# Optimization experiments

Hardware: AMD Instinct MI355X
Metric: run time of the kernel (lower is better)

Reference implementation:

```python
import math
import jax, jax.numpy as jnp
from jax import lax
import numpy as np

D_MODEL = 2048
BATCH = 4
SEQ = 8192
DEPTH = 1
DEC_BATCH = 32
DEC_SEQ = 64
PAST_LEN = 2048

CHUNK = 64
D_ATTN = D_MODEL // 2
D_HG = D_MODEL - D_ATTN
HEAD_DIM = 128
N_HEADS = D_ATTN // HEAD_DIM
N_KV = 2
GROUP = N_HEADS // N_KV
WINDOW = 128
N_WIN_CHUNKS = WINDOW // CHUNK
NUM_BUCKETS = 32
MAX_DISTANCE = 128
HG_DK = 128
HG_DV = 128
HG_HEADS = D_HG // HG_DV
HG_BLOCK = 16
D_FF = 5632
PLE_DIM = 256
EPS = 1e-6
NEG_INF = -1e30
IN_SPLITS = (D_ATTN, N_KV * HEAD_DIM, N_KV * HEAD_DIM, HG_HEADS * HG_DK, HG_HEADS * HG_DK, HG_HEADS * HG_DV, HG_HEADS * HG_DV)
D_IN = sum(IN_SPLITS)
IN_OFFSETS = tuple(int(o) for o in np.cumsum(IN_SPLITS)[:-1])


def rms_norm(x, gain):
    xf = x.astype(jnp.float32)
    y = xf * lax.rsqrt(jnp.mean(xf * xf, axis=-1, keepdims=True) + EPS)
    return (y * gain.astype(jnp.float32)).astype(x.dtype)


def swiglu_half_step(x, pre, post, w_gate, w_up, w_down):
    h = rms_norm(x, pre)
    y = (jax.nn.silu(h @ w_gate) * (h @ w_up)) @ w_down
    return x + 0.5 * rms_norm(y, post)


def t5_bucket(rel):
    half = NUM_BUCKETS // 2
    max_exact = half // 2
    n = jnp.abs(rel)
    nf = jnp.maximum(n, 1).astype(jnp.float32)
    large = max_exact + (jnp.log(nf / max_exact) / math.log(MAX_DISTANCE / max_exact) * (half - max_exact)).astype(jnp.int32)
    large = jnp.minimum(large, half - 1)
    return jnp.where(rel > 0, half, 0) + jnp.where(n < max_exact, n, large)


def rel_bias(table, n_q, n_k, offset):
    rel = jnp.arange(n_k)[None, :] - offset - jnp.arange(n_q)[:, None]
    return jnp.transpose(table[t5_bucket(rel)], (2, 0, 1)).astype(jnp.float32)


def attend(q, k, v, bias, sinks, key_mask=None):
    b, n, lq = q.shape[:3]
    lk = k.shape[2]
    qg = q.reshape(b, n, lq, N_KV, GROUP, HEAD_DIM)
    s = jnp.einsum('bnqkgd,bnskd->bnkgqs', qg, k).astype(jnp.float32) * (HEAD_DIM ** -0.5)
    s = s + bias.reshape(N_KV, GROUP, lq, lk)
    if key_mask is not None:
        s = jnp.where(key_mask[None, :, None, None, None, :], s, NEG_INF)
    sink = sinks.astype(jnp.float32).reshape(N_KV, GROUP, 1, 1)
    m = jnp.maximum(jnp.max(s, axis=-1, keepdims=True), sink)
    e = jnp.exp(s - m)
    p = e / (jnp.sum(e, axis=-1, keepdims=True) + jnp.exp(sink - m))
    o = jnp.einsum('bnkgqs,bnskd->bnqkgd', p.astype(v.dtype), v)
    return o.reshape(b, n, lq, N_HEADS * HEAD_DIM)


def swa_prompt(q, k, v, table, sinks):
    b, t = q.shape[:2]
    nc = t // CHUNK
    lk = (N_WIN_CHUNKS + 1) * CHUNK
    qb = q.reshape(b, nc, CHUNK, N_HEADS, HEAD_DIM)

    def band(a):
        ap = jnp.pad(a, ((0, 0), (WINDOW, 0), (0, 0), (0, 0))).reshape(b, nc + N_WIN_CHUNKS, CHUNK, N_KV, HEAD_DIM)
        return jnp.concatenate([ap[:, j:j + nc] for j in range(N_WIN_CHUNKS + 1)], axis=2)

    key_pos = jnp.arange(nc)[:, None] * CHUNK - WINDOW + jnp.arange(lk)[None, :]
    o = attend(qb, band(k), band(v), rel_bias(table, CHUNK, lk, WINDOW), sinks, key_pos >= 0)
    return o.reshape(b, t, N_HEADS * HEAD_DIM)


def swa_sample(q, k, v, k_cache, v_cache, table, sinks):
    b, t = q.shape[:2]
    wc = k_cache.shape[1]
    k_all = jnp.concatenate([k_cache.astype(k.dtype), k], axis=1)
    v_all = jnp.concatenate([v_cache.astype(v.dtype), v], axis=1)
    o = attend(q[:, None], k_all[:, None], v_all[:, None], rel_bias(table, t, wc + t, wc), sinks)
    return o.reshape(b, t, N_HEADS * HEAD_DIM), k_all[:, t:], v_all[:, t:]


def hgrn2_mixer(q, f_logit, i, g, lb, norm_gain, s0):
    b, t = q.shape[:2]
    f32 = jnp.float32
    lbf = lb.astype(f32)
    f = lbf + (1.0 - lbf) * jax.nn.sigmoid(f_logit.astype(f32))
    n_blk = -(-t // HG_BLOCK)
    pad = n_blk * HG_BLOCK - t

    def blocks(a, d):
        a = jnp.pad(a.astype(f32), ((0, 0), (0, pad), (0, 0))).reshape(b, n_blk, HG_BLOCK, HG_HEADS, d)
        return jnp.transpose(a, (1, 0, 3, 2, 4))

    qb = blocks(q, HG_DK)
    log_f = blocks(jnp.log(f), HG_DK)
    kb = blocks(1.0 - f, HG_DK)
    ib = blocks(i, HG_DV)
    cum = jnp.cumsum(log_f, axis=3)
    q_dec = qb * jnp.exp(cum)
    k_inv = kb * jnp.exp(-cum)
    k_end = kb * jnp.exp(cum[:, :, :, -1:, :] - cum)
    blk_decay = jnp.exp(cum[:, :, :, -1, :])
    causal = jnp.tril(jnp.ones((HG_BLOCK, HG_BLOCK), dtype=bool))
    a = jnp.where(causal, jnp.einsum('nbhtk,nbhsk->nbhts', q_dec, k_inv), 0.0)
    intra = jnp.einsum('nbhts,nbhsv->nbhtv', a, ib)

    def step(state, xs):
        q_d, k_e, iv, dec = xs
        out = jnp.einsum('bhtk,bhkv->bhtv', q_d, state)
        state = dec[..., None] * state + jnp.einsum('bhtk,bhtv->bhkv', k_e, iv)
        return state, out

    s_final, inter = lax.scan(step, s0.astype(f32), (q_dec, k_end, ib, blk_decay))
    o = jnp.transpose(intra + inter, (1, 0, 3, 2, 4)).reshape(b, n_blk * HG_BLOCK, HG_HEADS, HG_DV)[:, :t]
    o = rms_norm(o, norm_gain) * jax.nn.silu(g.astype(f32).reshape(b, t, HG_HEADS, HG_DV))
    return o.reshape(b, t, D_HG).astype(q.dtype), s_final.astype(s0.dtype)


def trunk_layer(x, p, lb, lp, table, s0, kv_cache):
    x = swiglu_half_step(x, lp['ffn1_pre'], lp['ffn1_post'], lp['ffn1_w_gate'], lp['ffn1_w_up'], lp['ffn1_w_down'])
    b, t = x.shape[:2]
    z = rms_norm(x, lp['mix_pre']) @ lp['w_in']
    qa, ka, va, qh, fh, ih, gh = jnp.split(z, IN_OFFSETS, axis=-1)
    qa = qa.reshape(b, t, N_HEADS, HEAD_DIM)
    ka = ka.reshape(b, t, N_KV, HEAD_DIM)
    va = va.reshape(b, t, N_KV, HEAD_DIM)
    if kv_cache is None:
        attn = swa_prompt(qa, ka, va, table, lp['attn_sinks'])
        keep = min(WINDOW, t)
        k_new, v_new = ka[:, t - keep:], va[:, t - keep:]
    else:
        attn, k_new, v_new = swa_sample(qa, ka, va, kv_cache[0], kv_cache[1], table, lp['attn_sinks'])
    rec, s_new = hgrn2_mixer(qh, fh, ih, gh, lb, lp['hgrn_norm'], s0)
    mix = jnp.concatenate([attn, rec], axis=-1) @ lp['w_out']
    x = x + rms_norm(mix, lp['mix_post'])
    x = swiglu_half_step(x, lp['ffn2_pre'], lp['ffn2_post'], lp['ffn2_w_gate'], lp['ffn2_w_up'], lp['ffn2_w_down'])
    h = rms_norm(x, lp['ple_pre'])
    y = jax.nn.sigmoid(h @ lp['w_ple_gate']) * (p @ lp['w_ple_proj'])
    x = x + rms_norm(y, lp['ple_post'])
    return x, k_new, v_new, s_new


def setup_inputs(seed: int = 0) -> dict:
    key = jax.random.key(seed)
    ks = jax.random.split(key, 32)
    f32 = jnp.float32

    def nrm(k, shape, scale):
        return jax.random.normal(k, shape, f32) * scale

    def gain(k, shape):
        return 1.0 + 0.05 * jax.random.normal(k, shape, f32)

    wc = min(WINDOW, PAST_LEN)
    return {
        'x_prompt': nrm(ks[0], (BATCH, SEQ, D_MODEL), 1.0),
        'x_sample': nrm(ks[1], (DEC_BATCH, DEC_SEQ, D_MODEL), 1.0),
        'cache_attn_k': nrm(ks[2], (DEPTH, DEC_BATCH, wc, N_KV, HEAD_DIM), 1.0),
        'cache_attn_v': nrm(ks[3], (DEPTH, DEC_BATCH, wc, N_KV, HEAD_DIM), 1.0),
        'state_hgrn': nrm(ks[4], (DEPTH, DEC_BATCH, HG_HEADS, HG_DK, HG_DV), 0.1),
        'p_prompt': nrm(ks[5], (DEPTH, BATCH, SEQ, PLE_DIM), 1.0),
        'p_sample': nrm(ks[6], (DEPTH, DEC_BATCH, DEC_SEQ, PLE_DIM), 1.0),
        'rel_bias_table': nrm(ks[7], (NUM_BUCKETS, N_HEADS), 0.5),
        'ffn1_pre': gain(ks[8], (DEPTH, D_MODEL)),
        'ffn1_post': gain(ks[9], (DEPTH, D_MODEL)),
        'ffn1_w_gate': nrm(ks[10], (DEPTH, D_MODEL, D_FF), D_MODEL ** -0.5),
        'ffn1_w_up': nrm(ks[11], (DEPTH, D_MODEL, D_FF), D_MODEL ** -0.5),
        'ffn1_w_down': nrm(ks[12], (DEPTH, D_FF, D_MODEL), D_FF ** -0.5),
        'mix_pre': gain(ks[13], (DEPTH, D_MODEL)),
        'mix_post': gain(ks[14], (DEPTH, D_MODEL)),
        'w_in': nrm(ks[15], (DEPTH, D_MODEL, D_IN), D_MODEL ** -0.5),
        'w_out': nrm(ks[16], (DEPTH, D_MODEL, D_MODEL), D_MODEL ** -0.5),
        'attn_sinks': nrm(ks[17], (DEPTH, N_HEADS), 0.5),
        'hgrn_lb_logits': nrm(ks[18], (DEPTH + 1, D_HG), 0.5),
        'hgrn_norm': gain(ks[19], (DEPTH, HG_DV)),
        'ffn2_pre': gain(ks[20], (DEPTH, D_MODEL)),
        'ffn2_post': gain(ks[21], (DEPTH, D_MODEL)),
        'ffn2_w_gate': nrm(ks[22], (DEPTH, D_MODEL, D_FF), D_MODEL ** -0.5),
        'ffn2_w_up': nrm(ks[23], (DEPTH, D_MODEL, D_FF), D_MODEL ** -0.5),
        'ffn2_w_down': nrm(ks[24], (DEPTH, D_FF, D_MODEL), D_FF ** -0.5),
        'ple_pre': gain(ks[25], (DEPTH, D_MODEL)),
        'ple_post': gain(ks[26], (DEPTH, D_MODEL)),
        'w_ple_gate': nrm(ks[27], (DEPTH, D_MODEL, D_MODEL), D_MODEL ** -0.5),
        'w_ple_proj': nrm(ks[28], (DEPTH, PLE_DIM, D_MODEL), PLE_DIM ** -0.5),
    }


def reference(x_prompt, x_sample, cache_attn_k, cache_attn_v, state_hgrn, p_prompt, p_sample,
              rel_bias_table, ffn1_pre, ffn1_post, ffn1_w_gate, ffn1_w_up, ffn1_w_down,
              mix_pre, mix_post, w_in, w_out, attn_sinks, hgrn_lb_logits, hgrn_norm,
              ffn2_pre, ffn2_post, ffn2_w_gate, ffn2_w_up, ffn2_w_down,
              ple_pre, ple_post, w_ple_gate, w_ple_proj):
    lower_bounds = jnp.cumsum(jax.nn.softmax(hgrn_lb_logits.astype(jnp.float32), axis=0), axis=0)
    yp, ys = x_prompt, x_sample
    kp_l, vp_l, sp_l, ks_l, vs_l, ss_l = [], [], [], [], [], []
    for l in range(DEPTH):
        lp = {
            'ffn1_pre': ffn1_pre[l], 'ffn1_post': ffn1_post[l], 'ffn1_w_gate': ffn1_w_gate[l],
            'ffn1_w_up': ffn1_w_up[l], 'ffn1_w_down': ffn1_w_down[l],
            'mix_pre': mix_pre[l], 'mix_post': mix_post[l], 'w_in': w_in[l], 'w_out': w_out[l],
            'attn_sinks': attn_sinks[l], 'hgrn_norm': hgrn_norm[l],
            'ffn2_pre': ffn2_pre[l], 'ffn2_post': ffn2_post[l], 'ffn2_w_gate': ffn2_w_gate[l],
            'ffn2_w_up': ffn2_w_up[l], 'ffn2_w_down': ffn2_w_down[l],
            'ple_pre': ple_pre[l], 'ple_post': ple_post[l], 'w_ple_gate': w_ple_gate[l], 'w_ple_proj': w_ple_proj[l],
        }
        s0_prompt = jnp.zeros((yp.shape[0], HG_HEADS, HG_DK, HG_DV), state_hgrn.dtype)
        yp, kp, vp, sp = trunk_layer(yp, p_prompt[l], lower_bounds[l], lp, rel_bias_table, s0_prompt, None)
        ys, kn, vn, sn = trunk_layer(ys, p_sample[l], lower_bounds[l], lp, rel_bias_table, state_hgrn[l],
                                     (cache_attn_k[l], cache_attn_v[l]))
        kp_l.append(kp); vp_l.append(vp); sp_l.append(sp)
        ks_l.append(kn); vs_l.append(vn); ss_l.append(sn)
    return (yp, ys, jnp.stack(kp_l), jnp.stack(vp_l), jnp.stack(sp_l), jnp.stack(ks_l), jnp.stack(vs_l), jnp.stack(ss_l))
```

## Files before the change

### kernel.hip

```cpp
#include <hip/hip_runtime.h>
#include <hip/hip_cooperative_groups.h>
#include <cstdio>
#include <cstdint>
namespace cg = cooperative_groups;
namespace pg8 {
#define PG8_LAS __attribute__((address_space(3)))
typedef unsigned short bf16_t;
typedef short bf16x8 __attribute__((ext_vector_type(8)));
typedef float f32x4 __attribute__((ext_vector_type(4)));
typedef unsigned u32x4 __attribute__((ext_vector_type(4)));
constexpr int BM = 256, BK = 64, HALF = 128, HTB = HALF * BK * 2  , STAGE_BYTES = 8 * HTB, NXCD = 8, WGM = 8;

__host__ __device__ __forceinline__ int lds_byte(int r, int c) { const int st = (r >> 4) * 2 + (c >> 5), rr = r & 15, cc = c & 31, ob = rr * 64 + cc * 2; return st * 1024 + (ob ^ (((ob >> 9) & 1) << 5)); }
__host__ __device__ __forceinline__ void stage_rc(int b, int& R, int& C) { const int st = b / 1024, sb = b % 1024, swz = sb ^ (((sb >> 9) & 1) << 5); R = (st >> 1) * 16 + swz / 64; C = (st & 1) * 32 + (swz % 64) / 2; }
__host__ __device__ __forceinline__ int perm32(int rho) { const int n = rho >> 4, i = rho & 15; return 8 * (i >> 2) + 4 * n + (i & 3); }

struct Unit { int pm, pn; };
struct Gemm { const bf16_t* A; const bf16_t* Bt; int M, N, K; int ld = 0; };

struct StaticOrder {
    int nM, nN, nwg, G, c;
    __host__ __device__ void init(int M, int N, int G_, int c_) { nM = M / BM; nN = N / BM; nwg = nM * nN; G = G_; c = c_; }
    __host__ __device__ bool next(int i, Unit& u) const {
        const long L = (long)i * G + c; if (L >= nwg) return false;
        int wgid = (int)L; { const int q = nwg / NXCD, r = nwg % NXCD, xcd = wgid % NXCD, off = wgid / NXCD; wgid = (xcd < r ? xcd * (q + 1) : r * (q + 1) + (xcd - r) * q) + off; }
        const int nig = WGM * nN, gid = wgid / nig, fm = gid * WGM, gsz = (nM - fm) < WGM ? (nM - fm) : WGM;
        u.pm = fm + ((wgid % nig) % gsz); u.pn = (wgid % nig) / gsz; return true;
    }
    __device__ __forceinline__ void a_ready(const Unit&) const {}
    __device__ __forceinline__ void done(const Unit&) const {}
};

template <int I0, int I1> struct RangeOrder : StaticOrder {
    __host__ __device__ bool next(int i, Unit& u) const { return (i + I0 < I1) && StaticOrder::next(i + I0, u); }
};
typedef __bf16 bf16x2_cv __attribute__((ext_vector_type(2)));
typedef float f32x2_cv __attribute__((ext_vector_type(2)));
__device__ __forceinline__ unsigned cvt_pk_bf16(float lo, float hi) { const f32x2_cv v = {lo, hi}; return __builtin_bit_cast(unsigned, __builtin_convertvector(v, bf16x2_cv)); }
__device__ __forceinline__ float bf_lo(unsigned u) { return __uint_as_float(u << 16); }
__device__ __forceinline__ float bf_hi(unsigned u) { return __uint_as_float(u & 0xffff0000u); }
__device__ __forceinline__ float sigmoidf_(float x) { return __builtin_amdgcn_rcpf(1.0f + __expf(-x)); }
__device__ __forceinline__ float siluf_(float x) { return x * sigmoidf_(x); }

struct EpiBf16 {
    static constexpr bool PERM = true, AFTER_DRAIN = false;
    bf16_t* O; int ldc; bool nt = false;
    __device__ __forceinline__ void operator()(const f32x4 (&acc)[2][2][4][2], const Unit& u, int wr, int wc, int fr, int fq) const {
        const int row0 = u.pm * BM + wr * 64 + fr, col0 = u.pn * BM + wc * 32 + 8 * fq;
#pragma unroll
        for (int ai = 0; ai < 2; ++ai)
#pragma unroll
            for (int m = 0; m < 4; ++m) { bf16_t* rowp = O + (size_t)(row0 + ai * HALF + m * 16) * ldc + col0;
#pragma unroll
                for (int bj = 0; bj < 2; ++bj) { const f32x4 v0 = acc[ai][bj][m][0], v1 = acc[ai][bj][m][1];
                    u32x4 w; w.x = cvt_pk_bf16(v0[0], v0[1]); w.y = cvt_pk_bf16(v0[2], v0[3]); w.z = cvt_pk_bf16(v1[0], v1[1]); w.w = cvt_pk_bf16(v1[2], v1[3]);
                    if (nt) __builtin_nontemporal_store(w, (u32x4*)(rowp + bj * HALF)); else *(u32x4*)(rowp + bj * HALF) = w; } }
    }
};
struct EpiF32Tile {
    static constexpr bool PERM = true, AFTER_DRAIN = false;
    float* P;
    __device__ __forceinline__ void operator()(const f32x4 (&acc)[2][2][4][2], const Unit&, int wr, int wc, int fr, int fq) const {
        const int row0 = wr * 64 + fr, col0 = wc * 32 + 8 * fq;
#pragma unroll
        for (int ai = 0; ai < 2; ++ai)
#pragma unroll
            for (int m = 0; m < 4; ++m) { float* rowp = P + (size_t)(row0 + ai * HALF + m * 16) * 256 + col0;
#pragma unroll
                for (int bj = 0; bj < 2; ++bj) { *(f32x4*)(rowp + bj * HALF) = acc[ai][bj][m][0]; *(f32x4*)(rowp + bj * HALF + 4) = acc[ai][bj][m][1]; } }
    }
};
struct EpiSwiGLU {
    static constexpr bool PERM = true, AFTER_DRAIN = false;
    bf16_t* O; int ldc;
    __device__ __forceinline__ void operator()(const f32x4 (&acc)[2][2][4][2], const Unit& u, int wr, int wc, int fr, int fq) const {
        const int row0 = u.pm * BM + wr * 64 + fr, col0 = u.pn * HALF + wc * 32 + 8 * fq;
#pragma unroll
        for (int ai = 0; ai < 2; ++ai)
#pragma unroll
// ... 298 lines not shown
    }
    {
        u32x4* ke = (u32x4*)(R + R_KE + k0 * 64);
#pragma unroll
        for (int e = 0; e < 2; ++e) {
            unsigned kep[16];
#pragma unroll
            for (int t2 = 0; t2 < 16; ++t2) kep[t2] = cvt_pk_bf16((e ? bf_hi(omp[2 * t2]) : bf_lo(omp[2 * t2])) * __expf(cum[e] - cv[2 * t2][e]), (e ? bf_hi(omp[2 * t2 + 1]) : bf_lo(omp[2 * t2 + 1])) * __expf(cum[e] - cv[2 * t2 + 1][e]));
#pragma unroll
            for (int q4 = 0; q4 < 4; ++q4) { ke[4 * e + q4] = (u32x4){kep[4 * q4], kep[4 * q4 + 1], kep[4 * q4 + 2], kep[4 * q4 + 3]}; }
        }
        float2 dd; dd.x = __expf(cum[0]); dd.y = __expf(cum[1]); *(float2*)(R + R_DEC + k0 * 4) = dd;
    }
    LDS_WAIT();
#pragma unroll
    for (int tb = 0; tb < 2; ++tb)
#pragma unroll
        for (int kk = 0; kk < 4; ++kk) {
            const u32x2 lo = *(const LAS u32x2*)(Xs + (16 * tb + c16) * 132 + 32 * kk + 4 * g), hi = *(const LAS u32x2*)(Xs + (16 * tb + c16) * 132 + 32 * kk + 16 + 4 * g);
            *(u32x4*)(R + R_QD + ((tb * 4 + kk) * 64 + lane) * 16) = (u32x4){lo.x, lo.y, hi.x, hi.y};
        }
    LDS_WAIT();
#pragma unroll
    for (int t = 0; t < 32; ++t) {
        const float q0 = bf_lo(qraw[t]), q1 = bf_hi(qraw[t]);
        *(LAS unsigned*)(Xs + t * 132 + k0) = cvt_pk_bf16(q0 * __expf(cv[t][0] - cv[15][0]), q1 * __expf(cv[t][1] - cv[15][1]));
    }
    LDS_WAIT();
    f32x4 a00 = {0.f, 0.f, 0.f, 0.f}, a10 = a00, a11 = a00;
#pragma unroll
    for (int kk = 0; kk < 4; ++kk) {
        bf16x8 qf[2], kf[2];
#pragma unroll
        for (int b = 0; b < 2; ++b) {
            const u32x2 qlo = *(const LAS u32x2*)(Xs + (16 * b + c16) * 132 + 32 * kk + 4 * g), qhi = *(const LAS u32x2*)(Xs + (16 * b + c16) * 132 + 32 * kk + 16 + 4 * g);
            const u32x2 klo = *(const LAS u32x2*)(Ys + (16 * b + c16) * 132 + 32 * kk + 4 * g), khi = *(const LAS u32x2*)(Ys + (16 * b + c16) * 132 + 32 * kk + 16 + 4 * g);
            qf[b] = __builtin_bit_cast(bf16x8, ((u32x4){qlo.x, qlo.y, qhi.x, qhi.y})); kf[b] = __builtin_bit_cast(bf16x8, ((u32x4){klo.x, klo.y, khi.x, khi.y}));
        }
        a00 = __builtin_amdgcn_mfma_f32_16x16x32_bf16(kf[0], qf[0], a00, 0, 0, 0);
        a10 = __builtin_amdgcn_mfma_f32_16x16x32_bf16(kf[0], qf[1], a10, 0, 0, 0);
        a11 = __builtin_amdgcn_mfma_f32_16x16x32_bf16(kf[1], qf[1], a11, 0, 0, 0);
    }
#pragma unroll
    for (int i = 0; i < 4; ++i) if (4 * g + i > c16) { a00[i] = 0.f; a11[i] = 0.f; }
    u32x2 w;
    w.x = cvt_pk_bf16(a00[0], a00[1]); w.y = cvt_pk_bf16(a00[2], a00[3]); *(u32x2*)(R + R_A + (c16 * 32 + 4 * g) * 2) = w;
    w.x = 0u; w.y = 0u; *(u32x2*)(R + R_A + (c16 * 32 + 16 + 4 * g) * 2) = w;
    w.x = cvt_pk_bf16(a10[0], a10[1]); w.y = cvt_pk_bf16(a10[2], a10[3]); *(u32x2*)(R + R_A + ((16 + c16) * 32 + 4 * g) * 2) = w;
    w.x = cvt_pk_bf16(a11[0], a11[1]); w.y = cvt_pk_bf16(a11[2], a11[3]); *(u32x2*)(R + R_A + ((16 + c16) * 32 + 16 + 4 * g) * 2) = w;
    LDS_WAIT();
}

constexpr int CH_NS = 4, CH_SLOT = 27648;
static_assert(CH_NS * CH_SLOT + 32768 <= 147392, "chain LDS: ring + state-copy exchange");
#define CH_RAWBAR() do { asm volatile("s_waitcnt lgkmcnt(0)" ::: "memory"); __builtin_amdgcn_s_barrier(); asm volatile("" ::: "memory"); } while (0)
__device__ __forceinline__ void ch_issue(const unsigned char* Rl, LAS unsigned char* dst, int wave) {
    __builtin_amdgcn_global_load_lds((const unsigned*)(Rl + wave * 1024), (LAS unsigned*)(dst + wave * 1024), 16, 0, 0);
    __builtin_amdgcn_global_load_lds((const unsigned*)(Rl + (wave + 8) * 1024), (LAS unsigned*)(dst + (wave + 8) * 1024), 16, 0, 0);
    __builtin_amdgcn_global_load_lds((const unsigned*)(Rl + (wave + 16) * 1024), (LAS unsigned*)(dst + (wave + 16) * 1024), 16, 0, 0);
    if (wave < 3) __builtin_amdgcn_global_load_lds((const unsigned*)(Rl + (wave + 24) * 1024), (LAS unsigned*)(dst + (wave + 24) * 1024), 16, 0, 0);
}
#define CH_WAITN(N) asm volatile("s_waitcnt vmcnt(%0)" :: "n"(N) : "memory")
#define CH_WAIT(EX) do { if (wave < 3) CH_WAITN(8); else if (wave < 4) CH_WAITN(6); else CH_WAITN(6 + (EX)); } while (0)
__device__ __forceinline__ void ch_out(const bf16x8 (&QDf)[2][4], const bf16x8 (&Af)[2], const bf16x8& ITo, const LAS unsigned char* sbp, bf16_t* mrow, int lane) {
    bf16x8 Sb[4];
#pragma unroll
    for (int kk = 0; kk < 4; ++kk) Sb[kk] = *(const LAS bf16x8*)(sbp + kk * 1024 + lane * 16);
    f32x4 o0 = {0.f, 0.f, 0.f, 0.f}, o1 = o0;
    o0 = __builtin_amdgcn_mfma_f32_16x16x32_bf16(ITo, Af[0], o0, 0, 0, 0);
    o1 = __builtin_amdgcn_mfma_f32_16x16x32_bf16(ITo, Af[1], o1, 0, 0, 0);
#pragma unroll
    for (int kk = 0; kk < 4; ++kk) { o0 = __builtin_amdgcn_mfma_f32_16x16x32_bf16(Sb[kk], QDf[0][kk], o0, 0, 0, 0); o1 = __builtin_amdgcn_mfma_f32_16x16x32_bf16(Sb[kk], QDf[1][kk], o1, 0, 0, 0); }
    u32x2 w; w.x = cvt_pk_bf16(o0[0], o0[1]); w.y = cvt_pk_bf16(o0[2], o0[3]);
    *(u32x2*)mrow = w;
    w.x = cvt_pk_bf16(o1[0], o1[1]); w.y = cvt_pk_bf16(o1[2], o1[3]);
    *(u32x2*)(mrow + (size_t)16 * D) = w;
}
__device__ __forceinline__ void hgrn_chain(const unsigned char* REC, const float* s0, float* sout, bf16_t* MIX,
                                           int cidx0, int nchunks, int h, int vhalf, LAS unsigned char* lds, int wave, int lane) {
    asm volatile("" : "+v"(lane)); __builtin_assume(lane >= 0 && lane < 64);
    const int c16 = lane & 15, g = lane >> 4, p = wave & 3, v0 = 64 * vhalf + 16 * p;
    const bool stw = wave < 4;
    LAS unsigned char* SB = lds + CH_NS * CH_SLOT;
    f32x4 S[8];
#pragma unroll
    for (int kb = 0; kb < 8; ++kb)
#pragma unroll
        for (int i = 0; i < 4; ++i) S[kb][i] = (s0 && stw) ? s0[(size_t)(16 * kb + 4 * g + i) * 128 + v0 + c16] : 0.f;
    bf16_t* mo = MIX + (size_t)(cidx0 * 32 + c16) * D + 1024 + h * 128 + v0 + 4 * g;
    const unsigned char* Rl = REC + ((size_t)cidx0 * 8 + h) * REC_STRIDE + lane * 16;
    const unsigned char* Rlast = Rl + (size_t)(nchunks - 1) * 8 * REC_STRIDE;
    asm volatile("s_waitcnt vmcnt(0)" ::: "memory");
    const unsigned char* Ri = Rl;
#pragma unroll
    for (int cc = 0; cc < CH_NS - 1; ++cc) { ch_issue(Ri, lds + cc * CH_SLOT, wave); Ri = Ri < Rlast ? Ri + 8 * REC_STRIDE : Rlast; }
    CH_WAIT(0);
    CH_RAWBAR();
    int slot = 0, islot = CH_NS - 1;
    bf16x8 QDf[2][4], Af[2], ITo;
    for (int c = 0; c < nchunks; ++c) {
        ch_issue(Ri, lds + islot * CH_SLOT, wave); Ri = Ri < Rlast ? Ri + 8 * REC_STRIDE : Rlast;
        islot = islot == CH_NS - 1 ? 0 : islot + 1;
        const LAS unsigned char* R = lds + slot * CH_SLOT;
        slot = slot == CH_NS - 1 ? 0 : slot + 1;
        if (stw) {
            bf16x8 KEf[8], ITf; f32x4 DEC[8];
#pragma unroll
            for (int kb = 0; kb < 8; ++kb) { DEC[kb] = *(const LAS f32x4*)(R + R_DEC + (16 * kb + 4 * g) * 4); KEf[kb] = *(const LAS bf16x8*)(R + R_KE + ((16 * kb + c16) * 32 + 8 * g) * 2); }
            ITf = *(const LAS bf16x8*)(R + R_IT + ((v0 + c16) * 32 + 8 * g) * 2);
            LAS unsigned char* sbp = SB + ((c & 1) * 4 + p) * 4096 + lane * 16;
#pragma unroll
            for (int kk = 0; kk < 4; ++kk) {
                u32x4 sb; sb.x = cvt_pk_bf16(S[2 * kk][0], S[2 * kk][1]); sb.y = cvt_pk_bf16(S[2 * kk][2], S[2 * kk][3]);
                sb.z = cvt_pk_bf16(S[2 * kk + 1][0], S[2 * kk + 1][1]); sb.w = cvt_pk_bf16(S[2 * kk + 1][2], S[2 * kk + 1][3]);
                *(LAS u32x4*)(sbp + kk * 1024) = sb;
            }
#pragma unroll
            for (int kb = 0; kb < 8; ++kb) S[kb] = __builtin_amdgcn_mfma_f32_16x16x32_bf16(KEf[kb], ITf, S[kb] * DEC[kb], 0, 0, 0);
        } else {
            if (c > 0) ch_out(QDf, Af, ITo, SB + (((c - 1) & 1) * 4 + p) * 4096, mo + (size_t)(c - 1) * 32 * D, lane);
            ITo = *(const LAS bf16x8*)(R + R_IT + ((v0 + c16) * 32 + 8 * g) * 2);
#pragma unroll
            for (int tb = 0; tb < 2; ++tb) {
                Af[tb] = *(const LAS bf16x8*)(R + R_A + ((16 * tb + c16) * 32 + 8 * g) * 2);
#pragma unroll
                for (int kk = 0; kk < 4; ++kk) QDf[tb][kk] = *(const LAS bf16x8*)(R + R_QD + ((tb * 4 + kk) * 64 + lane) * 16);
            }
        }
        if (c == 0) CH_WAIT(0); else if (c == 1) CH_WAIT(2); else if (c == 2) CH_WAIT(4); else CH_WAIT(6);
        CH_RAWBAR();
    }
    if (!stw) ch_out(QDf, Af, ITo, SB + (((nchunks - 1) & 1) * 4 + p) * 4096, mo + (size_t)(nchunks - 1) * 32 * D, lane);
    if (stw) {
#pragma unroll
        for (int kb = 0; kb < 8; ++kb)
#pragma unroll
            for (int i = 0; i < 4; ++i) sout[(size_t)(16 * kb + 4 * g + i) * 128 + v0 + c16] = S[kb][i];
    }
    asm volatile("s_waitcnt vmcnt(0)" ::: "memory");
    CH_RAWBAR();
}
__device__ __forceinline__ void rec_norm_pass(const bf16_t* Z, const float* gain, bf16_t* MIX, int gw, int NGW, int lane) {
    const int part = lane & 15;
    const f32x4 g0 = *(const f32x4*)(gain + 8 * part), g1 = *(const f32x4*)(gain + 8 * part + 4);
    const int p0 = gw * 4 + (lane >> 4), NP = M * 8, step = NGW * 4;
    u32x4 ov, gv;
    { const int m = p0 >> 3, h = p0 & 7; ov = *(const u32x4*)(MIX + (size_t)m * D + 1024 + h * 128 + 8 * part); gv = __builtin_nontemporal_load((const u32x4*)(Z + (size_t)m * DIN + ZHG + h * 128 + 8 * part)); }
    for (int p = p0; p < NP; p += step) {
        const int m = p >> 3, h = p & 7, pn = p + step < NP ? p + step : p, mn = pn >> 3, hn = pn & 7;
        bf16_t* op = MIX + (size_t)m * D + 1024 + h * 128 + 8 * part;
        const u32x4 ovn = *(const u32x4*)(MIX + (size_t)mn * D + 1024 + hn * 128 + 8 * part), gvn = __builtin_nontemporal_load((const u32x4*)(Z + (size_t)mn * DIN + ZHG + hn * 128 + 8 * part));
        float x[8] = {bf_lo(ov.x), bf_hi(ov.x), bf_lo(ov.y), bf_hi(ov.y), bf_lo(ov.z), bf_hi(ov.z), bf_lo(ov.w), bf_hi(ov.w)};
        float s = 0.f;
#pragma unroll
        for (int j = 0; j < 8; ++j) s += x[j] * x[j];
        s += __shfl_xor(s, 1); s += __shfl_xor(s, 2); s += __shfl_xor(s, 4); s += __shfl_xor(s, 8);
        const float rs = rsqrtf(s * (1.f / 128.f) + EPS);
        u32x4 w;
        w.x = cvt_pk_bf16(x[0] * rs * g0.x * siluf_(bf_lo(gv.x)), x[1] * rs * g0.y * siluf_(bf_hi(gv.x)));
        w.y = cvt_pk_bf16(x[2] * rs * g0.z * siluf_(bf_lo(gv.y)), x[3] * rs * g0.w * siluf_(bf_hi(gv.y)));
        w.z = cvt_pk_bf16(x[4] * rs * g1.x * siluf_(bf_lo(gv.z)), x[5] * rs * g1.y * siluf_(bf_hi(gv.z)));
        w.w = cvt_pk_bf16(x[6] * rs * g1.z * siluf_(bf_lo(gv.w)), x[7] * rs * g1.w * siluf_(bf_hi(gv.w)));
        *(u32x4*)op = w;
        ov = ovn; gv = gvn;
    }
}
constexpr int KS_STRIDE = 136, VT_STRIDE = 196;
constexpr int ATT_KS = 0, ATT_VT = 192 * KS_STRIDE * 2, ATT_BT = ATT_VT + 128 * VT_STRIDE * 2, ATT_END = ATT_BT + 4 * 256 * 4;
static_assert(ATT_END <= 131072, "attention LDS");
__device__ __forceinline__ void attn_item(const bf16_t* Z, const float* ck, const float* cv, const float* btab, const float* sinks, bf16_t* MIX, int item, LAS unsigned char* lds, int tid, int wave, int lane) {
    asm volatile("" : "+v"(tid), "+v"(lane)); __builtin_assume(lane >= 0 && lane < 64 && tid >= 0 && tid < 512);
    LAS bf16_t* Ks = (LAS bf16_t*)(lds + ATT_KS); LAS bf16_t* VTs = (LAS bf16_t*)(lds + ATT_VT); LAS float* bts = (LAS float*)(lds + ATT_BT);
    const bool prompt = item < 1024;
    int kvh, qrow0, krow0, kmin, sidx = 0;
    if (prompt) { const int b = item >> 8, c = (item >> 1) & 127; kvh = item & 1; qrow0 = b * 8192 + c * 64; krow0 = qrow0 - 128; kmin = c == 0 ? 128 : (c == 1 ? 64 : 0); }
    else { sidx = (item - 1024) >> 1; kvh = item & 1; qrow0 = MP + sidx * 64; krow0 = qrow0 - 128; kmin = 0; }
#pragma unroll 2
    for (int it = 0; it < 6; ++it) {
        const int task = tid + NTHR * it, kq = task & 3, key = (task >> 2) % 192, ch = (task / 768) * 4 + kq;
        u32x4 kv4 = {0u, 0u, 0u, 0u}, vv4 = {0u, 0u, 0u, 0u};
        if (!prompt && key < 128) {
            const float* kp = ck + ((size_t)(sidx * 128 + key) * 2 + kvh) * 128 + ch * 8; const float* vp = cv + ((size_t)(sidx * 128 + key) * 2 + kvh) * 128 + ch * 8;
            const f32x4 a = *(const f32x4*)kp, b = *(const f32x4*)(kp + 4), c = *(const f32x4*)vp, d = *(const f32x4*)(vp + 4);
            kv4 = (u32x4){cvt_pk_bf16(a.x, a.y), cvt_pk_bf16(a.z, a.w), cvt_pk_bf16(b.x, b.y), cvt_pk_bf16(b.z, b.w)};
            vv4 = (u32x4){cvt_pk_bf16(c.x, c.y), cvt_pk_bf16(c.z, c.w), cvt_pk_bf16(d.x, d.y), cvt_pk_bf16(d.z, d.w)};
        } else if (key >= kmin) {
// ... 138 lines not shown
    const int gw = bx * NWAVES + wave, NGW = G * NWAVES;
    unsigned char* ws = args.ws; float* out = args.out;
    unsigned* ctl = (unsigned*)(ws + WS_CTL);
    bf16_t* W1GU = (bf16_t*)(ws + WS_W1GU); bf16_t* W1D = (bf16_t*)(ws + WS_W1D); bf16_t* WIN = (bf16_t*)(ws + WS_WIN); bf16_t* WOUT = (bf16_t*)(ws + WS_WOUT);
    bf16_t* W2GU = (bf16_t*)(ws + WS_W2GU); bf16_t* W2D = (bf16_t*)(ws + WS_W2D); bf16_t* WPG = (bf16_t*)(ws + WS_WPG); bf16_t* WPP = (bf16_t*)(ws + WS_WPP);
    float* BTAB = (float*)(ws + WS_BTAB);
    bf16_t* XN = (bf16_t*)(ws + WS_XN); bf16_t* MIX = XN; bf16_t* H = (bf16_t*)(ws + WS_H); bf16_t* Zb = H; bf16_t* U = (bf16_t*)(ws + WS_U); bf16_t* Y = (bf16_t*)(ws + WS_Y);
    bf16_t* XB0 = (bf16_t*)out; bf16_t* XB1 = (bf16_t*)(ws + WS_H);
    float* PART = (float*)(ws + WS_PART); unsigned char* REC = ws + WS_Y; bf16_t* PB = (bf16_t*)(ws + WS_PB);
    const int lo = args.lo, hi = args.hi;
#define IN(k) (lo <= (k) && (k) < hi)
#define SEAM(k) do { if (IN(k) && IN((k) + 1)) { if ((k) == 0) grid.sync(); else xcd_barrier(xbar); } } while (0)
    {   volatile LAS unsigned* bst = (volatile LAS unsigned*)(lds + 147408);
        if (tid < 2) bst[tid] = 0u;
        __syncthreads(); }
    const XcdBarrier xbar = xcd_barrier_post(ctl + CW_BAR, (volatile LAS unsigned*)(lds + 147408));

    if (IN(0)) {
        LAS float* scr = (LAS float*)(lds + wave * 16384);
        constexpr int IT_BIG = 32 * 176;
        constexpr int NITEMS = 2 * IT_BIG;
        for (int it = gw; it < NITEMS; it += NGW) {
            int r = it;
            if (transpose_mat(r, args.in[I_F1G], D, FF, W1GU, 1, scr, lane)) continue;
            transpose_mat(r, args.in[I_F1U], D, FF, W1GU, 2, scr, lane);
        }
        f32x4 xv[8];
        { const f32x4* xr = (const f32x4*)(args.in[I_XP] + (size_t)gw * D) + lane;
#pragma unroll
          for (int j = 0; j < 8; ++j) xv[j] = __builtin_nontemporal_load(&xr[64 * j]); }
        for (int m = gw; m < M; m += NGW) {
            const int mn = m + NGW < M ? m + NGW : m;
            const float* xrow = (mn < MP) ? args.in[I_XP] + (size_t)mn * D : args.in[I_XS] + (size_t)(mn - MP) * D;
            f32x4 xn[8];
#pragma unroll
            for (int j = 0; j < 8; ++j) xn[j] = __builtin_nontemporal_load(&((const f32x4*)xrow + lane)[64 * j]);
            rms_row_to_bf16(xv, args.in[I_F1PRE], XN + (size_t)m * D, lane);
#pragma unroll
            for (int j = 0; j < 8; ++j) xv[j] = xn[j];
            const float* prow = (m < MP) ? args.in[I_PP] + (size_t)m * PLE : args.in[I_PS] + (size_t)(m - MP) * PLE;
            const f32x4 pv = __builtin_nontemporal_load(&((const f32x4*)prow)[lane]); u32x2 w; w.x = cvt_pk_bf16(pv.x, pv.y); w.y = cvt_pk_bf16(pv.z, pv.w);
            ((u32x2*)(PB + (size_t)m * PLE))[lane] = w;
        }
        if (bx == 0) {
            for (int i = tid; i < 8 * 256; i += NTHR) {
                const int h = i >> 8, idx = i & 255, rel = idx - 191, n = rel < 0 ? -rel : rel;
                const int large = 8 + (n >= 12) + (n >= 16) + (n >= 23) + (n >= 32) + (n >= 46) + (n >= 64) + (n >= 91);
                const int bucket = (rel > 0 ? 16 : 0) + (n < 8 ? n : large);
                BTAB[i] = args.in[I_TAB][bucket * 8 + h];
            }
        }
    }
    SEAM(0);
    if (IN(1)) { { pg8::Gemm g{XN, W1GU, M, 2 * FF, D}; pg8::StaticOrder S; S.init(M, 2 * FF, G, bx); pg8::EpiSwiGLU E{H, FF};
        pg8::gemm_phase<pg8::EpiSwiGLU, pg8::StaticOrder, true, true>(lds, g, S, E); }
        if (bx >= 96) { LAS float* scr = (LAS float*)(lds + wave * 16384); constexpr int IT_BIG = 32 * 176;
            for (int it = (bx - 96) * NWAVES + wave; it < 2 * IT_BIG; it += 160 * NWAVES) { int r = it;
                if (transpose_mat(r, args.in[I_F1D], FF, D, W1D, 0, scr, lane)) continue;
                transpose_mat(r, args.in[I_WIN], D, DIN, WIN, 0, scr, lane); } } }
    SEAM(1);
    if (IN(2)) {
        { pg8::Gemm g{H, W1D, M, D, FF}; pg8::RangeOrder<0, 4> S; S.init(M, D, G, bx); pg8::EpiBf16 E{Y, D};
          pg8::gemm_phase<pg8::EpiBf16, pg8::RangeOrder<0, 4>, true, true>(lds, g, S, E); }
        if (bx < 128) { const int hk = (bx & 1) * (FF / 2);
            pg8::Gemm g{H + hk, W1D + hk, M, D, FF / 2, FF}; pg8::RangeOrder<4, 5> S; S.init(M, D, G, bx >> 1); pg8::EpiF32Tile E{PART + (size_t)bx * 65536};
            pg8::gemm_phase<pg8::EpiF32Tile, pg8::RangeOrder<4, 5>, true, true>(lds, g, S, E); }
        else { LAS float* scr = (LAS float*)(lds + wave * 16384); constexpr int IT_BIG = 32 * 176;
            for (int it = (bx - 128) * NWAVES + wave; it < 2 * IT_BIG; it += 128 * NWAVES) { int r = it;
                if (transpose_mat(r, args.in[I_F2G], D, FF, W2GU, 1, scr, lane)) continue;
                transpose_mat(r, args.in[I_F2U], D, FF, W2GU, 2, scr, lane); } } }
    SEAM(2);
    if (IN(3)) norm_pass<false, true>(args.in[I_XP], args.in[I_XS], nullptr, Y, args.in[I_F1POST], 0.5f, args.in[I_MPRE], nullptr, XB0, XN, gw, NGW, lane, PART);
    SEAM(3);
    if (IN(4)) { { pg8::Gemm g{XN, WIN, M, DIN, D}; pg8::StaticOrder S; S.init(M, DIN, G, bx); pg8::EpiBf16 E{Zb, DIN, true};
        pg8::gemm_phase<pg8::EpiBf16, pg8::StaticOrder, true, true>(lds, g, S, E); }
        if (bx >= 176) { LAS float* scr = (LAS float*)(lds + wave * 16384); constexpr int IT_SQ = 32 * 64, IT_PP = 4 * 64;
            for (int it = (bx - 176) * NWAVES + wave; it < IT_SQ + IT_PP; it += 80 * NWAVES) { int r = it;
                if (transpose_mat(r, args.in[I_WOUT], D, D, WOUT, 0, scr, lane)) continue;
                transpose_mat(r, args.in[I_WPP], PLE, D, WPP, 0, scr, lane); } } }
    SEAM(4);
    if (IN(5)) {
        for (int cidx = bx; cidx < M / 32; cidx += G) hgrn_prep_item(Zb, args.in[I_LB], REC, cidx, wave, lds + wave * PREP_WSTRIDE, lane);
        const int gt = bx * NTHR + tid, NGT = G * NTHR;
        for (int idx = gt; idx < 2 * (131072 + 1048576); idx += NGT) {
            if (idx < 262144) { const int which = idx >> 17, r = idx & 131071, b = r >> 15, j = (r >> 8) & 127, c = r & 255;
                out[O_KP + idx] = __uint_as_float((unsigned)Zb[(size_t)(b * 8192 + 8064 + j) * DIN + ZK + which * 256 + c] << 16); }
            else { const int r2 = idx - 262144, which = r2 >> 20, r = r2 & 1048575, s = r >> 15, j = (r >> 8) & 127, c = r & 255;
                float v;
                if (j < 64) v = args.in[which ? I_CV : I_CK][(size_t)(s * 128 + 64 + j) * 256 + c];
                else v = __uint_as_float((unsigned)Zb[(size_t)(MP + s * 64 + j - 64) * DIN + ZK + which * 256 + c] << 16);
                out[O_KS + r2] = v; }
        }
    }
    SEAM(5);
    if (IN(6)) {
        LAS int* qslot = (LAS int*)(lds + 147392);
        constexpr int N_PCH = 64, N_ATT = 1088, N_SCH = 512, N_ALL = N_PCH + N_ATT + N_SCH;
        for (;;) {
            if (tid == 0) *qslot = (int)atomicAdd(ctl + CW_QUEUE, 1u);
            __syncthreads();
            const int it = *qslot;
            __syncthreads();
            if (it >= N_ALL) break;
            if (it < N_PCH) { const int ch = it >> 1, b = ch >> 3, h = ch & 7;
                hgrn_chain(REC, nullptr, out + O_SP + (size_t)ch * 16384, MIX, b * 256, 256, h, it & 1, lds, wave, lane); }
            else if (it < N_PCH + N_ATT) attn_item(Zb, args.in[I_CK], args.in[I_CV], BTAB, args.in[I_SINK], MIX, it - N_PCH, lds, tid, wave, lane);
            else { const int si = it - N_PCH - N_ATT, sc = si >> 1, s = sc >> 3, h = sc & 7;
                hgrn_chain(REC, args.in[I_ST] + (size_t)sc * 16384, out + O_SS + (size_t)sc * 16384, MIX, 1024 + s * 2, 2, h, si & 1, lds, wave, lane); }
        }
    }
    SEAM(6);
    if (IN(7)) rec_norm_pass(Zb, args.in[I_HN], MIX, gw, NGW, lane);
    SEAM(7);
    if (IN(8)) { { pg8::Gemm g{MIX, WOUT, M, D, D}; pg8::StaticOrder S; S.init(M, D, G, bx); pg8::EpiBf16 E{Y, D};
        pg8::gemm_phase<pg8::EpiBf16, pg8::StaticOrder, true, true>(lds, g, S, E); }
        if (G == 256 ? bx >= 64 : true) { pg8::Gemm g{PB, WPP, M, D, PLE}; pg8::StaticOrder S; if (G == 256) S.init(M, D, 192, bx - 64); else S.init(M, D, G, bx); pg8::EpiBf16 E{U, D};
            pg8::gemm_phase<pg8::EpiBf16, pg8::StaticOrder, true, true>(lds, g, S, E); } }
    SEAM(8);
    if (IN(9)) norm_pass<true, true>(nullptr, nullptr, XB0, Y, args.in[I_MPOST], 1.0f, args.in[I_F2PRE], nullptr, XB0, XN, gw, NGW, lane);
    SEAM(9);
    if (IN(10)) { { pg8::Gemm g{XN, W2GU, M, 2 * FF, D}; pg8::StaticOrder S; S.init(M, 2 * FF, G, bx); pg8::EpiSwiGLU E{H, FF};
        pg8::gemm_phase<pg8::EpiSwiGLU, pg8::StaticOrder, true, true>(lds, g, S, E); }
        if (bx >= 96) { LAS float* scr = (LAS float*)(lds + wave * 16384); constexpr int IT_BIG = 32 * 176, IT_SQ = 32 * 64;
            for (int it = (bx - 96) * NWAVES + wave; it < IT_BIG + IT_SQ; it += 160 * NWAVES) { int r = it;
                if (transpose_mat(r, args.in[I_F2D], FF, D, W2D, 0, scr, lane)) continue;
                transpose_mat(r, args.in[I_WPG], D, D, WPG, 0, scr, lane); } } }
    SEAM(10);
    if (IN(11)) {
        { pg8::Gemm g{H, W2D, M, D, FF}; pg8::RangeOrder<0, 4> S; S.init(M, D, G, bx); pg8::EpiBf16 E{Y, D};
          pg8::gemm_phase<pg8::EpiBf16, pg8::RangeOrder<0, 4>, true, true>(lds, g, S, E); }
        if (bx < 128) { const int hk = (bx & 1) * (FF / 2);
            pg8::Gemm g{H + hk, W2D + hk, M, D, FF / 2, FF}; pg8::RangeOrder<4, 5> S; S.init(M, D, G, bx >> 1); pg8::EpiF32Tile E{PART + (size_t)bx * 65536};
            pg8::gemm_phase<pg8::EpiF32Tile, pg8::RangeOrder<4, 5>, true, true>(lds, g, S, E); } }
    SEAM(11);
    if (IN(12)) norm_pass<true, true>(nullptr, nullptr, XB0, Y, args.in[I_F2POST], 0.5f, args.in[I_PPRE], nullptr, XB1, XN, gw, NGW, lane, PART);
    SEAM(12);
    if (IN(14)) { pg8::Gemm g{XN, WPG, M, D, D}; pg8::StaticOrder S; S.init(M, D, G, bx); pg8::EpiSigMul E{Y, U, D};
        pg8::gemm_phase<pg8::EpiSigMul, pg8::StaticOrder, true, true>(lds, g, S, E); }
    SEAM(14);
    if (IN(15)) norm_pass<true, false>(nullptr, nullptr, XB1, Y, args.in[I_PPOST], 1.0f, nullptr, out, nullptr, nullptr, gw, NGW, lane);
#undef IN
#undef SEAM
}

extern "C" void kernel_launch(void* const* d_in, const int* in_sizes, int n_in, void* d_out, int out_size, void* d_ws, size_t ws_size, hipStream_t stream) {
    static int grid = 0;
    if (grid == 0) {
        if (n_in != 29 || (size_t)out_size != O_END || ws_size < WS_END) { fprintf(stderr, "kernel_launch: unexpected sizes n_in %d out %d ws %zu\n", n_in, out_size, ws_size); grid = -1; return; }
        int dev = 0, cus = 0, per_cu = 0;
        hipGetDevice(&dev); hipDeviceGetAttribute(&cus, hipDeviceAttributeMultiprocessorCount, dev);
        if (hipFuncSetAttribute((const void*)hybrid_fwd, hipFuncAttributeMaxDynamicSharedMemorySize, LDS_BYTES) != hipSuccess) { fprintf(stderr, "kernel_launch: hipFuncSetAttribute failed\n"); grid = -1; return; }
        if (hipOccupancyMaxActiveBlocksPerMultiprocessor(&per_cu, (const void*)hybrid_fwd, NTHR, LDS_BYTES) != hipSuccess || per_cu < 1) per_cu = 1;
        (void)hipGetLastError();
        grid = cus * per_cu;
        if (grid != 256) { fprintf(stderr, "kernel_launch: this build needs a 256-workgroup grid (got %d)\n", grid); grid = -1; return; }
        fprintf(stderr, "kernel_launch: grid %d (cus %d x %d)\n", grid, cus, per_cu);
    }
    if (grid < 0) return;
    hipMemsetAsync((char*)d_ws + WS_CTL, 0, CTL_BYTES, stream);
    Args a{};
    for (int i = 0; i < 29; ++i) a.in[i] = (const float*)d_in[i];
    a.out = (float*)d_out; a.ws = (unsigned char*)d_ws; a.lo = 0; a.hi = NPHASE;
    void* kargs[] = {&a};
    hipError_t e = hipLaunchCooperativeKernel((const void*)hybrid_fwd, dim3(grid), dim3(NTHR), kargs, LDS_BYTES, stream);
    if (e != hipSuccess) fprintf(stderr, "kernel_launch: cooperative launch failed: %s (grid %d)\n", hipGetErrorString(e), grid);
}
```

Measured before the change: 6.455 ms.

## Fold HGRN chain output into state waves and narrow GEMM tile group width

The HGRN chain previously split work between waves: four waves updated the state and handed it through an LDS exchange buffer, while the other four computed the chunk output one chunk behind. Now the four state waves compute the output themselves straight from their register state, which removes the LDS state exchange and its extra buffer. The remaining waves only issue prefetch loads, and the wait counts are adjusted to match. Separately, the super-tile group width for three large GEMMs drops from 8 to 4 rows to change L2 reuse. The chain loses the overlap between output and state work, so the serial critical path per chunk gets longer.

```diff
diff --git a/kernel.hip b/kernel.hip
--- a/kernel.hip
+++ b/kernel.hip
@@ -19,12 +19,12 @@
 struct Gemm { const bf16_t* A; const bf16_t* Bt; int M, N, K; int ld = 0; };
 
 struct StaticOrder {
-    int nM, nN, nwg, G, c;
+    int nM, nN, nwg, G, c; int wgm = WGM;
     __host__ __device__ void init(int M, int N, int G_, int c_) { nM = M / BM; nN = N / BM; nwg = nM * nN; G = G_; c = c_; }
     __host__ __device__ bool next(int i, Unit& u) const {
         const long L = (long)i * G + c; if (L >= nwg) return false;
         int wgid = (int)L; { const int q = nwg / NXCD, r = nwg % NXCD, xcd = wgid % NXCD, off = wgid / NXCD; wgid = (xcd < r ? xcd * (q + 1) : r * (q + 1) + (xcd - r) * q) + off; }
-        const int nig = WGM * nN, gid = wgid / nig, fm = gid * WGM, gsz = (nM - fm) < WGM ? (nM - fm) : WGM;
+        const int nig = wgm * nN, gid = wgid / nig, fm = gid * wgm, gsz = (nM - fm) < wgm ? (nM - fm) : wgm;
         u.pm = fm + ((wgid % nig) % gsz); u.pn = (wgid % nig) / gsz; return true;
     }
     __device__ __forceinline__ void a_ready(const Unit&) const {}
@@ -429,7 +429,7 @@
 }
 
 constexpr int CH_NS = 4, CH_SLOT = 27648;
-static_assert(CH_NS * CH_SLOT + 32768 <= 147392, "chain LDS: ring + state-copy exchange");
+static_assert(CH_NS * CH_SLOT <= 131072, "chain LDS");
 #define CH_RAWBAR() do { asm volatile("s_waitcnt lgkmcnt(0)" ::: "memory"); __builtin_amdgcn_s_barrier(); asm volatile("" ::: "memory"); } while (0)
 __device__ __forceinline__ void ch_issue(const unsigned char* Rl, LAS unsigned char* dst, int wave) {
     __builtin_amdgcn_global_load_lds((const unsigned*)(Rl + wave * 1024), (LAS unsigned*)(dst + wave * 1024), 16, 0, 0);
@@ -438,32 +438,17 @@
     if (wave < 3) __builtin_amdgcn_global_load_lds((const unsigned*)(Rl + (wave + 24) * 1024), (LAS unsigned*)(dst + (wave + 24) * 1024), 16, 0, 0);
 }
 #define CH_WAITN(N) asm volatile("s_waitcnt vmcnt(%0)" :: "n"(N) : "memory")
-#define CH_WAIT(EX) do { if (wave < 3) CH_WAITN(8); else if (wave < 4) CH_WAITN(6); else CH_WAITN(6 + (EX)); } while (0)
-__device__ __forceinline__ void ch_out(const bf16x8 (&QDf)[2][4], const bf16x8 (&Af)[2], const bf16x8& ITo, const LAS unsigned char* sbp, bf16_t* mrow, int lane) {
-    bf16x8 Sb[4];
-#pragma unroll
-    for (int kk = 0; kk < 4; ++kk) Sb[kk] = *(const LAS bf16x8*)(sbp + kk * 1024 + lane * 16);
-    f32x4 o0 = {0.f, 0.f, 0.f, 0.f}, o1 = o0;
-    o0 = __builtin_amdgcn_mfma_f32_16x16x32_bf16(ITo, Af[0], o0, 0, 0, 0);
-    o1 = __builtin_amdgcn_mfma_f32_16x16x32_bf16(ITo, Af[1], o1, 0, 0, 0);
-#pragma unroll
-    for (int kk = 0; kk < 4; ++kk) { o0 = __builtin_amdgcn_mfma_f32_16x16x32_bf16(Sb[kk], QDf[0][kk], o0, 0, 0, 0); o1 = __builtin_amdgcn_mfma_f32_16x16x32_bf16(Sb[kk], QDf[1][kk], o1, 0, 0, 0); }
-    u32x2 w; w.x = cvt_pk_bf16(o0[0], o0[1]); w.y = cvt_pk_bf16(o0[2], o0[3]);
-    *(u32x2*)mrow = w;
-    w.x = cvt_pk_bf16(o1[0], o1[1]); w.y = cvt_pk_bf16(o1[2], o1[3]);
-    *(u32x2*)(mrow + (size_t)16 * D) = w;
-}
+#define CH_WAIT(EX) do { if (wave < 3) CH_WAITN(8 + (EX)); else if (wave == 3) CH_WAITN(6 + (EX)); else CH_WAITN(6); } while (0)
 __device__ __forceinline__ void hgrn_chain(const unsigned char* REC, const float* s0, float* sout, bf16_t* MIX,
                                            int cidx0, int nchunks, int h, int vhalf, LAS unsigned char* lds, int wave, int lane) {
     asm volatile("" : "+v"(lane)); __builtin_assume(lane >= 0 && lane < 64);
-    const int c16 = lane & 15, g = lane >> 4, p = wave & 3, v0 = 64 * vhalf + 16 * p;
-    const bool stw = wave < 4;
-    LAS unsigned char* SB = lds + CH_NS * CH_SLOT;
+    const int c16 = lane & 15, g = lane >> 4, v0 = 64 * vhalf + 16 * (wave & 3);
+    const bool comp = wave < 4;
     f32x4 S[8];
 #pragma unroll
     for (int kb = 0; kb < 8; ++kb)
 #pragma unroll
-        for (int i = 0; i < 4; ++i) S[kb][i] = (s0 && stw) ? s0[(size_t)(16 * kb + 4 * g + i) * 128 + v0 + c16] : 0.f;
+        for (int i = 0; i < 4; ++i) S[kb][i] = (s0 && comp) ? s0[(size_t)(16 * kb + 4 * g + i) * 128 + v0 + c16] : 0.f;
     bf16_t* mo = MIX + (size_t)(cidx0 * 32 + c16) * D + 1024 + h * 128 + v0 + 4 * g;
     const unsigned char* Rl = REC + ((size_t)cidx0 * 8 + h) * REC_STRIDE + lane * 16;
     const unsigned char* Rlast = Rl + (size_t)(nchunks - 1) * 8 * REC_STRIDE;
@@ -474,41 +459,45 @@
     CH_WAIT(0);
     CH_RAWBAR();
     int slot = 0, islot = CH_NS - 1;
-    bf16x8 QDf[2][4], Af[2], ITo;
     for (int c = 0; c < nchunks; ++c) {
         ch_issue(Ri, lds + islot * CH_SLOT, wave); Ri = Ri < Rlast ? Ri + 8 * REC_STRIDE : Rlast;
         islot = islot == CH_NS - 1 ? 0 : islot + 1;
         const LAS unsigned char* R = lds + slot * CH_SLOT;
         slot = slot == CH_NS - 1 ? 0 : slot + 1;
-        if (stw) {
-            bf16x8 KEf[8], ITf; f32x4 DEC[8];
+        if (comp) {
+            bf16x8 QDf[2][4], KEf[8], ITf, Af[2]; f32x4 DEC[8];
 #pragma unroll
             for (int kb = 0; kb < 8; ++kb) { DEC[kb] = *(const LAS f32x4*)(R + R_DEC + (16 * kb + 4 * g) * 4); KEf[kb] = *(const LAS bf16x8*)(R + R_KE + ((16 * kb + c16) * 32 + 8 * g) * 2); }
             ITf = *(const LAS bf16x8*)(R + R_IT + ((v0 + c16) * 32 + 8 * g) * 2);
-            LAS unsigned char* sbp = SB + ((c & 1) * 4 + p) * 4096 + lane * 16;
+#pragma unroll
+            for (int tb = 0; tb < 2; ++tb) {
+                Af[tb] = *(const LAS bf16x8*)(R + R_A + ((16 * tb + c16) * 32 + 8 * g) * 2);
+#pragma unroll
+                for (int kk = 0; kk < 4; ++kk) QDf[tb][kk] = *(const LAS bf16x8*)(R + R_QD + ((tb * 4 + kk) * 64 + lane) * 16);
+            }
+            bf16x8 Sb[4];
 #pragma unroll
             for (int kk = 0; kk < 4; ++kk) {
                 u32x4 sb; sb.x = cvt_pk_bf16(S[2 * kk][0], S[2 * kk][1]); sb.y = cvt_pk_bf16(S[2 * kk][2], S[2 * kk][3]);
                 sb.z = cvt_pk_bf16(S[2 * kk + 1][0], S[2 * kk + 1][1]); sb.w = cvt_pk_bf16(S[2 * kk + 1][2], S[2 * kk + 1][3]);
-                *(LAS u32x4*)(sbp + kk * 1024) = sb;
+                Sb[kk] = __builtin_bit_cast(bf16x8, sb);
             }
 #pragma unroll
             for (int kb = 0; kb < 8; ++kb) S[kb] = __builtin_amdgcn_mfma_f32_16x16x32_bf16(KEf[kb], ITf, S[kb] * DEC[kb], 0, 0, 0);
-        } else {
-            if (c > 0) ch_out(QDf, Af, ITo, SB + (((c - 1) & 1) * 4 + p) * 4096, mo + (size_t)(c - 1) * 32 * D, lane);
-            ITo = *(const LAS bf16x8*)(R + R_IT + ((v0 + c16) * 32 + 8 * g) * 2);
-#pragma unroll
-            for (int tb = 0; tb < 2; ++tb) {
-                Af[tb] = *(const LAS bf16x8*)(R + R_A + ((16 * tb + c16) * 32 + 8 * g) * 2);
-#pragma unroll
-                for (int kk = 0; kk < 4; ++kk) QDf[tb][kk] = *(const LAS bf16x8*)(R + R_QD + ((tb * 4 + kk) * 64 + lane) * 16);
-            }
-        }
-        if (c == 0) CH_WAIT(0); else if (c == 1) CH_WAIT(2); else if (c == 2) CH_WAIT(4); else CH_WAIT(6);
+            f32x4 o0 = {0.f, 0.f, 0.f, 0.f}, o1 = o0;
+            o0 = __builtin_amdgcn_mfma_f32_16x16x32_bf16(ITf, Af[0], o0, 0, 0, 0);
+            o1 = __builtin_amdgcn_mfma_f32_16x16x32_bf16(ITf, Af[1], o1, 0, 0, 0);
+#pragma unroll
+            for (int kk = 0; kk < 4; ++kk) { o0 = __builtin_amdgcn_mfma_f32_16x16x32_bf16(Sb[kk], QDf[0][kk], o0, 0, 0, 0); o1 = __builtin_amdgcn_mfma_f32_16x16x32_bf16(Sb[kk], QDf[1][kk], o1, 0, 0, 0); }
+            u32x2 w; w.x = cvt_pk_bf16(o0[0], o0[1]); w.y = cvt_pk_bf16(o0[2], o0[3]);
+            *(u32x2*)(mo + (size_t)c * 32 * D) = w;
+            w.x = cvt_pk_bf16(o1[0], o1[1]); w.y = cvt_pk_bf16(o1[2], o1[3]);
+            *(u32x2*)(mo + (size_t)c * 32 * D + (size_t)16 * D) = w;
+        }
+        if (c == 0) CH_WAIT(2); else if (c == 1) CH_WAIT(4); else CH_WAIT(6);
         CH_RAWBAR();
     }
-    if (!stw) ch_out(QDf, Af, ITo, SB + (((nchunks - 1) & 1) * 4 + p) * 4096, mo + (size_t)(nchunks - 1) * 32 * D, lane);
-    if (stw) {
+    if (comp) {
 #pragma unroll
         for (int kb = 0; kb < 8; ++kb)
 #pragma unroll
@@ -753,7 +742,7 @@
         }
     }
     SEAM(0);
-    if (IN(1)) { { pg8::Gemm g{XN, W1GU, M, 2 * FF, D}; pg8::StaticOrder S; S.init(M, 2 * FF, G, bx); pg8::EpiSwiGLU E{H, FF};
+    if (IN(1)) { { pg8::Gemm g{XN, W1GU, M, 2 * FF, D}; pg8::StaticOrder S; S.wgm = 4; S.init(M, 2 * FF, G, bx); pg8::EpiSwiGLU E{H, FF};
         pg8::gemm_phase<pg8::EpiSwiGLU, pg8::StaticOrder, true, true>(lds, g, S, E); }
         if (bx >= 96) { LAS float* scr = (LAS float*)(lds + wave * 16384); constexpr int IT_BIG = 32 * 176;
             for (int it = (bx - 96) * NWAVES + wave; it < 2 * IT_BIG; it += 160 * NWAVES) { int r = it;
@@ -773,7 +762,7 @@
     SEAM(2);
     if (IN(3)) norm_pass<false, true>(args.in[I_XP], args.in[I_XS], nullptr, Y, args.in[I_F1POST], 0.5f, args.in[I_MPRE], nullptr, XB0, XN, gw, NGW, lane, PART);
     SEAM(3);
-    if (IN(4)) { { pg8::Gemm g{XN, WIN, M, DIN, D}; pg8::StaticOrder S; S.init(M, DIN, G, bx); pg8::EpiBf16 E{Zb, DIN, true};
+    if (IN(4)) { { pg8::Gemm g{XN, WIN, M, DIN, D}; pg8::StaticOrder S; S.wgm = 4; S.init(M, DIN, G, bx); pg8::EpiBf16 E{Zb, DIN, true};
         pg8::gemm_phase<pg8::EpiBf16, pg8::StaticOrder, true, true>(lds, g, S, E); }
         if (bx >= 176) { LAS float* scr = (LAS float*)(lds + wave * 16384); constexpr int IT_SQ = 32 * 64, IT_PP = 4 * 64;
             for (int it = (bx - 176) * NWAVES + wave; it < IT_SQ + IT_PP; it += 80 * NWAVES) { int r = it;
@@ -820,7 +809,7 @@
     SEAM(8);
     if (IN(9)) norm_pass<true, true>(nullptr, nullptr, XB0, Y, args.in[I_MPOST], 1.0f, args.in[I_F2PRE], nullptr, XB0, XN, gw, NGW, lane);
     SEAM(9);
-    if (IN(10)) { { pg8::Gemm g{XN, W2GU, M, 2 * FF, D}; pg8::StaticOrder S; S.init(M, 2 * FF, G, bx); pg8::EpiSwiGLU E{H, FF};
+    if (IN(10)) { { pg8::Gemm g{XN, W2GU, M, 2 * FF, D}; pg8::StaticOrder S; S.wgm = 4; S.init(M, 2 * FF, G, bx); pg8::EpiSwiGLU E{H, FF};
         pg8::gemm_phase<pg8::EpiSwiGLU, pg8::StaticOrder, true, true>(lds, g, S, E); }
         if (bx >= 96) { LAS float* scr = (LAS float*)(lds + wave * 16384); constexpr int IT_BIG = 32 * 176, IT_SQ = 32 * 64;
             for (int it = (bx - 96) * NWAVES + wave; it < IT_BIG + IT_SQ; it += 160 * NWAVES) { int r = it;
```

New measurement: 6.434 ms. Within noise of the previous version (-0.3%).
